# Performance work log

Measured on AMD Instinct MI355X. Metric: run time of the kernel, lower is better.

## Reference

```python
"""Bidirectional hybrid encoder trunk: interleaved multi-scale pooling mixer and bidirectional RWKV-7 time mixing, each wrapped by a macaron pair of half-step SwiGLU FFNs.

Layer i (pre-RMSNorm before every sub-layer, plain residual adds):
  h = h + 0.5 * SwiGLU_a(rms(h))
  h = h + Mixer_{i mod 2}(rms(h))   # 0: multi-scale pooling, 1: bidirectional RWKV-7
  h = h + 0.5 * SwiGLU_b(rms(h))
followed by one final RMSNorm.
Input x: (BATCH, SEQ, D_MODEL) float32. Output: (BATCH, SEQ, D_MODEL).
"""
import jax, jax.numpy as jnp
from jax import lax

D_MODEL = 2048
BATCH = 4
SEQ = 4096
DEPTH = 2

N_MIXERS = 2
N_POOL_LAYERS = (DEPTH + 1) // 2
N_RWKV_LAYERS = DEPTH // 2
D_FF = 5632
POOL_WINDOWS = (2, 4, 8, 16)
N_POOL_GROUPS = len(POOL_WINDOWS)
POOL_GROUP = D_MODEL // N_POOL_GROUPS
HEAD_SIZE = 64
N_HEADS = D_MODEL // HEAD_SIZE
D_DECAY_LORA = 96
D_AAA_LORA = 96
D_GATE_LORA = 256
N_DIRS = 2
RMS_EPS = 1e-6
GN_EPS = 64e-5


def rms_norm(x, g):
    xf = x.astype(jnp.float32)
    y = xf * lax.rsqrt(jnp.mean(xf * xf, axis=-1, keepdims=True) + RMS_EPS)
    return (y * g.astype(jnp.float32)).astype(x.dtype)


def swiglu(x, w_gate, w_up, w_down):
    return (jax.nn.silu(x @ w_gate) * (x @ w_up)) @ w_down


def pool_mixer(x, w_grp, scale):
    B, S, D = x.shape
    xf = x.astype(jnp.float32).reshape(B, S, N_POOL_GROUPS, POOL_GROUP)
    cs = jnp.concatenate([jnp.zeros_like(xf[:, :1]), jnp.cumsum(xf, axis=1)], axis=1)
    t = jnp.arange(S)
    outs = []
    for g, w in enumerate(POOL_WINDOWS):
        lo = jnp.clip(t - w // 2, 0, S)
        hi = jnp.clip(t - w // 2 + w, 0, S)
        csg = cs[:, :, g]
        win_sum = csg[:, hi] - csg[:, lo]
        cnt = (hi - lo).astype(jnp.float32)[None, :, None]
        outs.append(win_sum / cnt - xf[:, :, g])
    pooled = jnp.stack(outs, axis=2).astype(x.dtype)
    y = jnp.einsum('bsgc,gcd->bsgd', pooled, w_grp).reshape(B, S, D)
    return y * scale


def centred_shift_delta(x):
    zero = jnp.zeros_like(x[:, :1])
    prev = jnp.concatenate([zero, x[:, :-1]], axis=1)
    nxt = jnp.concatenate([x[:, 1:], zero], axis=1)
    return 0.5 * (prev + nxt) - x


def wkv7_scan(r, decay, k, v, a_vec, b, reverse):
    B, S, H, N = r.shape

    def step(state, inp):
        r_t, w_t, k_t, v_t, a_t, b_t = inp
        sa = jnp.einsum('bhij,bhj->bhi', state, a_t)
        state = (state * w_t[:, :, None, :] + sa[..., None] * b_t[:, :, None, :]
                 + v_t[..., None] * k_t[:, :, None, :])
        y = jnp.einsum('bhij,bhj->bhi', state, r_t)
        return state, y

    s0 = jnp.zeros((B, H, N, N), jnp.float32)
    xs = tuple(jnp.moveaxis(z, 1, 0) for z in (r, decay, k, v, a_vec, b))
    _, ys = lax.scan(step, s0, xs, reverse=reverse)
    return jnp.moveaxis(ys, 0, 1)


def rwkv7_bidir_mixer(x, mu, w_r, w_k, w_v, w_o, w0, w1, w2, a0, a1, a2, g1, g2,
                      k_k, k_a, r_k, ln_w, ln_b):
    B, S, D = x.shape
    f32 = jnp.float32
    heads = lambda z: z.astype(f32).reshape(B, S, N_HEADS, HEAD_SIZE)
    xx = centred_shift_delta(x)
    xr, xw, xk, xv, xa, xg = [x + xx * mu[i] for i in range(6)]
    r = xr @ w_r
    k = xk @ w_k
    v = xv @ w_v
    g = jax.nn.sigmoid(xg @ g1) @ g2
    kk = heads(k * k_k)
    kk = kk / jnp.maximum(jnp.sqrt(jnp.sum(kk * kk, axis=-1, keepdims=True)), 1e-12)
    rh, vh = heads(r), heads(v)
    y_sum = jnp.zeros((B, S, N_HEADS, HEAD_SIZE), f32)
    bonus = jnp.zeros((B, S, N_HEADS, HEAD_SIZE), f32)
    for d, rev in enumerate((False, True)):
        w_log = -jax.nn.softplus(-(w0[d] + jnp.tanh(xw @ w1[d]) @ w2[d]).astype(f32)) - 0.5
        decay = jnp.exp(-jnp.exp(w_log))
        a = jax.nn.sigmoid((a0[d] + (xa @ a1[d]) @ a2[d]).astype(f32))
        kd = heads(k.astype(f32) * (1.0 + (a - 1.0) * k_a.astype(f32)))
        ah = heads(a)
        y_sum = y_sum + wkv7_scan(rh, heads(decay), kd, vh, -kk, kk * ah, rev)
        bonus = bonus + jnp.sum(rh * kd * r_k.astype(f32), axis=-1, keepdims=True) * vh
    mean = jnp.mean(y_sum, axis=-1, keepdims=True)
    var = jnp.mean(jnp.square(y_sum - mean), axis=-1, keepdims=True)
    gn = ((y_sum - mean) * lax.rsqrt(var + GN_EPS)).reshape(B, S, D)
    gn = gn * ln_w.astype(f32) + ln_b.astype(f32)
    out = (gn + bonus.reshape(B, S, D)).astype(x.dtype) * g
    return out @ w_o


def setup_inputs(seed: int = 0) -> dict:
    key = jax.random.key(seed)
    ks = iter(jax.random.split(key, 48))
    nrm = lambda shape, s: jax.random.normal(next(ks), shape, jnp.float32) * s
    D, F, L, NP, NR = D_MODEL, D_FF, DEPTH, N_POOL_LAYERS, N_RWKV_LAYERS
    base_w0 = -6.5 + 5.0 * jnp.linspace(0.0, 1.0, D) ** 0.85
    return {
        'x': nrm((BATCH, SEQ, D), 1.0),
        'ffn1_norm': 1.0 + nrm((L, D), 0.05),
        'ffn1_gate': nrm((L, D, F), D ** -0.5),
        'ffn1_up': nrm((L, D, F), D ** -0.5),
        'ffn1_down': nrm((L, F, D), F ** -0.5),
        'mix_norm': 1.0 + nrm((L, D), 0.05),
        'ffn2_norm': 1.0 + nrm((L, D), 0.05),
        'ffn2_gate': nrm((L, D, F), D ** -0.5),
        'ffn2_up': nrm((L, D, F), D ** -0.5),
        'ffn2_down': nrm((L, F, D), F ** -0.5),
        'pool_w': nrm((NP, N_POOL_GROUPS, POOL_GROUP, POOL_GROUP), POOL_GROUP ** -0.5),
        'pool_scale': 1.0 + nrm((NP, D), 0.1),
        'rwkv_mu': jax.random.uniform(next(ks), (NR, 6, D), jnp.float32),
        'rwkv_wr': nrm((NR, D, D), D ** -0.5),
        'rwkv_wk': nrm((NR, D, D), D ** -0.5),
        'rwkv_wv': nrm((NR, D, D), D ** -0.5),
        'rwkv_wo': nrm((NR, D, D), D ** -0.5),
        'rwkv_w0': base_w0 + nrm((NR, N_DIRS, D), 0.1),
        'rwkv_w1': nrm((NR, N_DIRS, D, D_DECAY_LORA), 0.3 * D ** -0.5),
        'rwkv_w2': nrm((NR, N_DIRS, D_DECAY_LORA, D), 0.3 * D_DECAY_LORA ** -0.5),
        'rwkv_a0': nrm((NR, N_DIRS, D), 0.1),
        'rwkv_a1': nrm((NR, N_DIRS, D, D_AAA_LORA), D ** -0.5),
        'rwkv_a2': nrm((NR, N_DIRS, D_AAA_LORA, D), 0.3 * D_AAA_LORA ** -0.5),
        'rwkv_g1': nrm((NR, D, D_GATE_LORA), D ** -0.5),
        'rwkv_g2': nrm((NR, D_GATE_LORA, D), D_GATE_LORA ** -0.5),
        'rwkv_kk': 0.85 + nrm((NR, D), 0.05),
        'rwkv_ka': 1.0 + nrm((NR, D), 0.05),
        'rwkv_rk': nrm((NR, N_HEADS, HEAD_SIZE), 0.1),
        'rwkv_lnw': 1.0 + nrm((NR, D), 0.05),
        'rwkv_lnb': nrm((NR, D), 0.02),
        'final_norm': 1.0 + nrm((D,), 0.05),
    }


def reference(x, ffn1_norm, ffn1_gate, ffn1_up, ffn1_down, mix_norm,
              ffn2_norm, ffn2_gate, ffn2_up, ffn2_down, pool_w, pool_scale,
              rwkv_mu, rwkv_wr, rwkv_wk, rwkv_wv, rwkv_wo, rwkv_w0, rwkv_w1, rwkv_w2,
              rwkv_a0, rwkv_a1, rwkv_a2, rwkv_g1, rwkv_g2, rwkv_kk, rwkv_ka, rwkv_rk,
              rwkv_lnw, rwkv_lnb, final_norm):
    h = x
    for i in range(DEPTH):
        h = h + 0.5 * swiglu(rms_norm(h, ffn1_norm[i]), ffn1_gate[i], ffn1_up[i], ffn1_down[i])
        hn = rms_norm(h, mix_norm[i])
        j = i // N_MIXERS
        if i % N_MIXERS == 0:
            m = pool_mixer(hn, pool_w[j], pool_scale[j])
        else:
            m = rwkv7_bidir_mixer(hn, rwkv_mu[j], rwkv_wr[j], rwkv_wk[j], rwkv_wv[j], rwkv_wo[j],
                                  rwkv_w0[j], rwkv_w1[j], rwkv_w2[j], rwkv_a0[j], rwkv_a1[j],
                                  rwkv_a2[j], rwkv_g1[j], rwkv_g2[j], rwkv_kk[j], rwkv_ka[j],
                                  rwkv_rk[j], rwkv_lnw[j], rwkv_lnb[j])
        h = h + m
        h = h + 0.5 * swiglu(rms_norm(h, ffn2_norm[i]), ffn2_gate[i], ffn2_up[i], ffn2_down[i])
    return rms_norm(h, final_norm)
```

## Files before the change

### kernel.hip

```cpp
#include <hip/hip_runtime.h>
#include <hip/hip_cooperative_groups.h>
#include <cstdio>
namespace cg = cooperative_groups;

#ifndef REP_MASK
#define REP_MASK 0
#endif
#ifndef MK_SINGLE
#define MK_SINGLE 1
#endif

#define LAS __attribute__((address_space(3)))
typedef unsigned short bf16_t;
typedef short bf16x8 __attribute__((ext_vector_type(8)));
typedef float f32x4 __attribute__((ext_vector_type(4)));
typedef float f32x2 __attribute__((ext_vector_type(2)));
typedef unsigned u32x4 __attribute__((ext_vector_type(4)));
typedef unsigned u32x2 __attribute__((ext_vector_type(2)));
typedef _Float16 h8 __attribute__((ext_vector_type(8)));

constexpr int M_ = 16384, D_ = 2048, F_ = 5632, S_ = 4096, NH_ = 32;
constexpr int NPHASE = 21;
constexpr int LDS_BYTES = 131072 + 16;
constexpr size_t MiB = 1ull << 20;
constexpr size_t O_WRT = 0 * MiB, O_WKT = 8 * MiB, O_WVT = 16 * MiB, O_WOT = 24 * MiB, O_W1C = 32 * MiB, O_A1C = 33 * MiB, O_G1C = 34 * MiB;
constexpr size_t O_W2T0 = 35 * MiB, O_W2T1 = 36 * MiB, O_A2T0 = 37 * MiB, O_A2T1 = 38 * MiB, O_G2T = 39 * MiB, O_POOLT = 40 * MiB;
constexpr size_t O_BAR = 42 * MiB;
constexpr size_t O_XN = 70 * MiB;
constexpr size_t O_AGU = 134 * MiB, O_AD = 178 * MiB, O_BGU = 200 * MiB, O_BD = 244 * MiB;
constexpr size_t O_U = 266 * MiB;
constexpr size_t O_X6 = 70 * MiB;
constexpr size_t O_R = 454 * MiB, O_K = 518 * MiB, O_V = 582 * MiB, O_LW = 646 * MiB, O_LA = 654 * MiB, O_LG = 662 * MiB, O_BS = 670 * MiB;
constexpr size_t O_E0 = 70 * MiB, O_E1 = 134 * MiB, O_A0 = 198 * MiB, O_A1 = 262 * MiB, O_G = 326 * MiB, O_POST = 390 * MiB;
constexpr size_t WS_NEED = 674 * MiB;

struct Params {
    const float* in[31];
    float* out;
    unsigned char* ws;
    int ph_lo, ph_hi;
};

#define GAS __attribute__((address_space(1)))
__device__ __forceinline__ const float* pin(const Params& p, int i) { asm volatile("" : "+s"(i)); return p.in[i]; }
__device__ __forceinline__ unsigned cvt_pk_bf16(float lo, float hi) { unsigned r; asm volatile("v_cvt_pk_bf16_f32 %0, %1, %2" : "=v"(r) : "v"(lo), "v"(hi)); return r; }
__device__ __forceinline__ unsigned pk_h2(float a, float b) { auto h = __builtin_amdgcn_cvt_pkrtz(a, b); return __builtin_bit_cast(unsigned, h); }
__device__ __forceinline__ float bf_lo(unsigned w) { return __builtin_bit_cast(float, w << 16); }
__device__ __forceinline__ float bf_hi(unsigned w) { return __builtin_bit_cast(float, w & 0xffff0000u); }
template <int CTRL> __device__ __forceinline__ float dpp_f(float v) {
    return __builtin_bit_cast(float, __builtin_amdgcn_update_dpp(0, __builtin_bit_cast(int, v), CTRL, 0xF, 0xF, true));
}
__device__ __forceinline__ float red8(float v) { v += dpp_f<0xB1>(v); v += dpp_f<0x4E>(v); v += dpp_f<0x141>(v); return v; }
__device__ __forceinline__ float wave_sum(float v) {
    v += dpp_f<0xB1>(v); v += dpp_f<0x4E>(v); v += dpp_f<0x141>(v); v += dpp_f<0x140>(v);
    const int iv = __builtin_bit_cast(int, v);
    const float r0 = __builtin_bit_cast(float, __builtin_amdgcn_readlane(iv, 0)), r1 = __builtin_bit_cast(float, __builtin_amdgcn_readlane(iv, 16));
    const float r2 = __builtin_bit_cast(float, __builtin_amdgcn_readlane(iv, 32)), r3 = __builtin_bit_cast(float, __builtin_amdgcn_readlane(iv, 48));
    return (r0 + r1) + (r2 + r3);
}
__device__ __forceinline__ float sigmoidf_(float x) { return __builtin_amdgcn_rcpf(1.f + __expf(-x)); }
#define LDS_WAIT() asm volatile("s_waitcnt lgkmcnt(0)" ::: "memory")


#define XB_TMO      128
#define XB_XCNT(j)  (256  + 64 * (j))
#define XB_XSUB(j)  (1280 + 64 * (j))
#define XB_XGEN(j)  (2304 + 64 * (j))
#define XB_TOP      3328
#define XB_TOPGEN   3392
#define XCD_BAR_WORDS 3456
#define XB_SPIN_CAP (1u << 18)
__device__ __forceinline__ unsigned xb_ld(unsigned* p)              { return __hip_atomic_load(p, __ATOMIC_RELAXED, __HIP_MEMORY_SCOPE_AGENT); }
__device__ __forceinline__ unsigned xb_add(unsigned* p, unsigned v) { return __hip_atomic_fetch_add(p, v, __ATOMIC_RELAXED, __HIP_MEMORY_SCOPE_AGENT); }
__device__ __forceinline__ unsigned xb_xcc_id() { return (unsigned)__builtin_amdgcn_s_getreg((3 << 11) | 20) & 0xFu; }
#define XB_SPIN(cond, bar) do { unsigned _sp = 0; while (cond) { __builtin_amdgcn_s_sleep(1); \
    if ((++_sp & 255u) == 0u) { if (xb_ld(&(bar)[XB_TMO])) break; if (_sp > XB_SPIN_CAP) { atomicAdd(&(bar)[XB_TMO], 1u); break; } } } } while (0)
struct XcdBarrier { unsigned* bar; unsigned x; volatile LAS unsigned* st; };
__device__ __forceinline__ void xcd_barrier_complete(unsigned* bar, unsigned x, unsigned& nloc, unsigned& nx) {
    const unsigned G = gridDim.x;
    unsigned sum, cnt, mine, sp = 0u;
    for (;;) {
        sum = 0u; cnt = 0u; mine = 0u;
#pragma unroll
        for (unsigned j = 0; j < 16; ++j) { const unsigned c = xb_ld(&bar[XB_XCNT(j)]); sum += c; cnt += (c > 0u) ? 1u : 0u; mine = (j == x) ? c : mine; }
        if (sum == G) break;
        __builtin_amdgcn_s_sleep(1);
        if ((++sp & 255u) == 0u) { if (xb_ld(&bar[XB_TMO])) break; if (sp > XB_SPIN_CAP) { atomicAdd(&bar[XB_TMO], 1u); break; } }
    }
    nloc = mine > 0u ? mine : 1u; nx = cnt > 0u ? cnt : 1u;
}
__device__ __forceinline__ void xcd_barrier(const XcdBarrier& b, bool leader_thread) {
    asm volatile("s_waitcnt vmcnt(0)" ::: "memory");
    __syncthreads();
    if (leader_thread) {
        unsigned* bar = b.bar;
        __builtin_amdgcn_s_waitcnt(0);
        unsigned nloc = b.st[0], nx = b.st[1];
        if (nloc == 0u) { xcd_barrier_complete(bar, b.x, nloc, nx); b.st[0] = nloc; b.st[1] = nx; }
        const unsigned old = xb_add(&bar[XB_XSUB(b.x)], 1u);
        const unsigned gen = old / nloc;
        if (old + 1u == (gen + 1u) * nloc) {
            __builtin_amdgcn_fence(__ATOMIC_RELEASE, "agent");
            asm volatile("s_waitcnt vmcnt(0)" ::: "memory");
            const unsigned og = xb_add(&bar[XB_TOP], 1u);
            const unsigned tg = og / nx;
            if (og + 1u == (tg + 1u) * nx) xb_add(&bar[XB_TOPGEN], 1u);
            else XB_SPIN(xb_ld(&bar[XB_TOPGEN]) == tg, bar);
            __builtin_amdgcn_fence(__ATOMIC_ACQUIRE, "agent");
            xb_add(&bar[XB_XGEN(b.x)], 1u);
            asm volatile("s_waitcnt vmcnt(0)" ::: "memory");
        } else {
            XB_SPIN(xb_ld(&bar[XB_XGEN(b.x)]) == gen, bar);
            __builtin_amdgcn_fence(__ATOMIC_ACQUIRE, "agent");
            asm volatile("s_waitcnt vmcnt(0)" ::: "memory");
        }
    }
    __syncthreads();
}

__device__ __forceinline__ void tr_load(const float* src, int N, int k0, int n0, float (&v)[32], int lane) {
#pragma unroll
    for (int i = 0; i < 32; ++i) v[i] = src[(size_t)(k0 + 2 * i + (lane >> 5)) * N + n0 + (lane & 31)];
}
__device__ __forceinline__ void tr_store(const float (&v)[32], int k0, int n0, bf16_t* dst, int ldd, int mode, int row0, int col0, const float* scale, LAS float* scr, int lane) {
#pragma unroll
    for (int i = 0; i < 32; ++i) {
// ... 372 lines not shown
    unsigned char* ws;
    __device__ __forceinline__ void operator()(const f32x4 (&acc)[2][2][4][2], const Unit& u, int wr, int wc, int fr, int fq) const {
        const int job = u.job;
        const int row0 = u.pm * BM + wr * 64 + fr, col0 = u.pn * BM + wc * 32 + 8 * fq;
        const size_t obase = job == 0 ? O_R : (job == 1 ? O_K : (job == 2 ? O_V : (job == 3 ? O_LW : (job == 4 ? O_LA : O_LG))));
        const int ldc = job < 3 ? D_ : 256;
        unsigned short* outp = (unsigned short*)(ws + obase) + (size_t)row0 * ldc + col0;
        const float c0 = job == 3 ? 1.f : 0.f, c1 = job == 3 ? -2.f : 1.f, c2 = job == 3 ? 2.f : -1.f;
        const bool act = (job == 3) || (job == 5), f16 = job < 3;
#pragma unroll
        for (int ai = 0; ai < 2; ++ai)
#pragma unroll
            for (int m = 0; m < 4; ++m) {
                unsigned short* rowp = outp + (size_t)(ai * HALF + m * 16) * ldc;
#pragma unroll
                for (int bj = 0; bj < 2; ++bj) {
                    f32x4 v0 = acc[ai][bj][m][0], v1 = acc[ai][bj][m][1];
                    if (act) {
#pragma unroll
                        for (int j = 0; j < 4; ++j) { v0[j] = c0 + c1 * __builtin_amdgcn_rcpf(1.f + __expf(c2 * v0[j])); v1[j] = c0 + c1 * __builtin_amdgcn_rcpf(1.f + __expf(c2 * v1[j])); }
                    }
                    u32x4 w;
                    if (f16) { w.x = pk_h2(v0[0], v0[1]); w.y = pk_h2(v0[2], v0[3]); w.z = pk_h2(v1[0], v1[1]); w.w = pk_h2(v1[2], v1[3]); }
                    else { w.x = cvt_pk_bf16(v0[0], v0[1]); w.y = cvt_pk_bf16(v0[2], v0[3]); w.z = cvt_pk_bf16(v1[0], v1[1]); w.w = cvt_pk_bf16(v1[2], v1[3]); }
                    *(u32x4*)(rowp + bj * HALF) = w;
                }
            }
    }
};
struct EpiLora2 {
    static constexpr bool PERM = true;
    unsigned char* ws; const float* w0; const float* a0;
    __device__ __forceinline__ void operator()(const f32x4 (&acc)[2][2][4][2], const Unit& u, int wr, int wc, int fr, int fq) const {
        const int job = u.job;
        const int row0 = u.pm * BM + wr * 64 + fr, col0 = u.pn * BM + wc * 32 + 8 * fq;
        const size_t obase = job == 0 ? O_E0 : (job == 1 ? O_E1 : (job == 2 ? O_A0 : (job == 3 ? O_A1 : O_G)));
        unsigned short* outp = (unsigned short*)(ws + obase) + (size_t)row0 * D_ + col0;
        const float* bias = (job < 2 ? (w0 + (size_t)job * D_) : (a0 + (size_t)(job & 1) * D_)) + col0;
        const float osc = job < 2 ? 0.60653065971f : 1.f;
        const bool act = job < 4;
#pragma unroll
        for (int bj = 0; bj < 2; ++bj) {
            f32x4 b0 = (f32x4){0.f, 0.f, 0.f, 0.f}, b1 = b0;
            if (act) { b0 = *(const f32x4*)(bias + bj * HALF); b1 = *(const f32x4*)(bias + bj * HALF + 4); }
#pragma unroll
            for (int ai = 0; ai < 2; ++ai)
#pragma unroll
                for (int m = 0; m < 4; ++m) {
                    unsigned short* rowp = outp + (size_t)(ai * HALF + m * 16) * D_;
                    f32x4 v0 = acc[ai][bj][m][0] + b0, v1 = acc[ai][bj][m][1] + b1;
                    if (act) {
#pragma unroll
                        for (int j = 0; j < 4; ++j) { v0[j] = osc * sigmoidf_(v0[j]); v1[j] = osc * sigmoidf_(v1[j]); }
                    }
                    u32x4 w; w.x = pk_h2(v0[0], v0[1]); w.y = pk_h2(v0[2], v0[3]); w.z = pk_h2(v1[0], v1[1]); w.w = pk_h2(v1[2], v1[3]);
                    *(u32x4*)(rowp + bj * HALF) = w;
                    __builtin_amdgcn_sched_barrier(0);
                }
        }
    }
};

constexpr int SC_T = 32;
constexpr int SC_AV = 0, SC_WR = SC_T * 32 * 4, SC_W = 2 * SC_T * 32 * 4, SC_BK = SC_W + SC_T * 64 * 4, SC_V = SC_BK + SC_T * 64 * 4, SC_SC = SC_V + SC_T * 64 * 4, SC_Y = SC_SC + SC_T * 2 * 4, SC_A = SC_Y + SC_T * 64 * 4, SC_BUF = SC_A + SC_T * 64 * 4;
constexpr int SC_ZERO = 2 * SC_BUF;
typedef _Float16 half2_t __attribute__((ext_vector_type(2)));
__device__ __forceinline__ float dot2h(unsigned a, unsigned b, float c) { return __builtin_amdgcn_fdot2(__builtin_bit_cast(half2_t, a), __builtin_bit_cast(half2_t, b), c, false); }
__device__ __forceinline__ void red8x4(float& a, float& b, float& c, float& d) {
    asm volatile("s_nop 1\n\t"
                 "v_add_f32_dpp %0, %0, %0 quad_perm:[1,0,3,2] row_mask:0xf bank_mask:0xf\n\t"
                 "v_add_f32_dpp %1, %1, %1 quad_perm:[1,0,3,2] row_mask:0xf bank_mask:0xf\n\t"
                 "v_add_f32_dpp %2, %2, %2 quad_perm:[1,0,3,2] row_mask:0xf bank_mask:0xf\n\t"
                 "v_add_f32_dpp %3, %3, %3 quad_perm:[1,0,3,2] row_mask:0xf bank_mask:0xf\n\t"
                 "v_add_f32_dpp %0, %0, %0 quad_perm:[2,3,0,1] row_mask:0xf bank_mask:0xf\n\t"
                 "v_add_f32_dpp %1, %1, %1 quad_perm:[2,3,0,1] row_mask:0xf bank_mask:0xf\n\t"
                 "v_add_f32_dpp %2, %2, %2 quad_perm:[2,3,0,1] row_mask:0xf bank_mask:0xf\n\t"
                 "v_add_f32_dpp %3, %3, %3 quad_perm:[2,3,0,1] row_mask:0xf bank_mask:0xf\n\t"
                 "v_add_f32_dpp %0, %0, %0 row_half_mirror row_mask:0xf bank_mask:0xf\n\t"
                 "v_add_f32_dpp %1, %1, %1 row_half_mirror row_mask:0xf bank_mask:0xf\n\t"
                 "v_add_f32_dpp %2, %2, %2 row_half_mirror row_mask:0xf bank_mask:0xf\n\t"
                 "v_add_f32_dpp %3, %3, %3 row_half_mirror row_mask:0xf bank_mask:0xf"
                 : "+v"(a), "+v"(b), "+v"(c), "+v"(d));
}
#define SC_BARRIER() do { asm volatile("s_waitcnt lgkmcnt(0)" ::: "memory"); __builtin_amdgcn_s_barrier(); asm volatile("" ::: "memory"); } while (0)
__device__ __forceinline__ void scan_phase(const Params& p, unsigned char* ws, LAS unsigned char* lds, int tid, int lane, int wave, int bid, int nb) {
    const float* k_k = pin(p, 25); const float* k_a = pin(p, 26); const float* r_k = pin(p, 27);
    for (int chain = bid; chain < 256; chain += nb) {
        const int d = chain & 1, hh = (chain >> 1) & 31, b = chain >> 6;
        const unsigned short* Rg = (const unsigned short*)(ws + O_R);
        const unsigned short* Kg = (const unsigned short*)(ws + O_K);
        const unsigned short* Vg = (const unsigned short*)(ws + O_V);
        unsigned short* Eg = (unsigned short*)(ws + (d ? O_E1 : O_E0));
        const unsigned short* Ag = (const unsigned short*)(ws + (d ? O_A1 : O_A0));
        float* BSg = (float*)(ws + O_BS) + (size_t)d * M_ * NH_;
        __syncthreads();
        if (wave >= 4) {
            const int lid = tid - 256, s = lid >> 3, j0 = 8 * (lid & 7), ch = hh * 64 + j0;
            float kkc[8], kac[8], rkc[8];
#pragma unroll
            for (int i = 0; i < 8; ++i) { kkc[i] = k_k[ch + i]; kac[i] = k_a[ch + i]; rkc[i] = r_k[ch + i]; }
            if (lid < 32) ((LAS unsigned*)(lds + SC_ZERO))[lid] = 0u;
            h8 r8, k8, v8, e8, a8;
            { const int t = d ? (S_ - 1 - s) : s; const size_t off = ((size_t)b * S_ + t) * D_ + ch;
              r8 = *(const GAS h8*)(Rg + off); k8 = *(const GAS h8*)(Kg + off); v8 = *(const GAS h8*)(Vg + off); e8 = *(const GAS h8*)(Eg + off); a8 = *(const GAS h8*)(Ag + off); }
            for (int ci = -1; ci < S_ / SC_T; ++ci) {
                if (ci >= 1) {
                    const int cj = ci - 1; const int st = cj * SC_T + s; const int t = d ? (S_ - 1 - st) : st;
                    const LAS unsigned char* fb = lds + (cj & 1) * SC_BUF;
                    const LAS float* yb = (const LAS float*)(fb + SC_Y) + s * 64 + j0; const LAS float* ab = (const LAS float*)(fb + SC_A) + s * 64 + j0; const LAS float* vv = (const LAS float*)(fb + SC_V) + s * 64 + j0;
                    const f32x2 bk2 = *(const LAS f32x2*)((const LAS float*)(fb + SC_SC) + s * 2);
                    const f32x4 y0 = *(const LAS f32x4*)yb + *(const LAS f32x4*)ab * bk2.x + *(const LAS f32x4*)vv * bk2.y, y1 = *(const LAS f32x4*)(yb + 4) + *(const LAS f32x4*)(ab + 4) * bk2.x + *(const LAS f32x4*)(vv + 4) * bk2.y;
                    u32x4 w; w.x = cvt_pk_bf16(y0.x, y0.y); w.y = cvt_pk_bf16(y0.z, y0.w); w.z = cvt_pk_bf16(y1.x, y1.y); w.w = cvt_pk_bf16(y1.z, y1.w);
                    *(GAS u32x4*)(Eg + ((size_t)b * S_ + t) * D_ + ch) = w;
                }
                if (ci + 1 < S_ / SC_T) {
                    const int cj = ci + 1; const int st = cj * SC_T + s; const int t = d ? (S_ - 1 - st) : st;
                    const size_t m = (size_t)b * S_ + t;
                    h8 r8n = r8, k8n = k8, v8n = v8, e8n = e8, a8n = a8;
                    if (cj + 1 < S_ / SC_T) {
                        const int st2 = (cj + 1) * SC_T + s; const int t2 = d ? (S_ - 1 - st2) : st2; const size_t off2 = ((size_t)b * S_ + t2) * D_ + ch;
                        r8n = *(const GAS h8*)(Rg + off2); k8n = *(const GAS h8*)(Kg + off2); v8n = *(const GAS h8*)(Vg + off2); e8n = *(const GAS h8*)(Eg + off2); a8n = *(const GAS h8*)(Ag + off2);
                    }
                    float kk[8], ss = 0.f;
#pragma unroll
                    for (int i = 0; i < 8; ++i) { kk[i] = (float)k8[i] * kkc[i]; ss += kk[i] * kk[i]; }
                    ss = red8(ss);
                    const float inv = fminf(__builtin_amdgcn_rsqf(ss), 1e12f);
                    float av[8], wv[8], bb[8], kd[8], wrr[8], br = 0.f, kr = 0.f, bsum = 0.f;
#pragma unroll
                    for (int i = 0; i < 8; ++i) {
                        const float rr = (float)r8[i], kf = (float)k8[i], af = (float)a8[i];
                        kk[i] *= inv; av[i] = -kk[i]; wv[i] = __expf(-(float)e8[i]); bb[i] = kk[i] * af; kd[i] = kf * (1.f + (af - 1.f) * kac[i]); wrr[i] = wv[i] * rr;
                        br += bb[i] * rr; kr += kd[i] * rr; bsum += rr * kd[i] * rkc[i];
                    }
                    br = red8(br); kr = red8(kr); bsum = red8(bsum);
                    LAS unsigned char* buf = lds + (cj & 1) * SC_BUF;
                    *(LAS u32x4*)((LAS unsigned*)(buf + SC_AV) + s * 32 + (j0 >> 1)) = (u32x4){pk_h2(av[0], av[1]), pk_h2(av[2], av[3]), pk_h2(av[4], av[5]), pk_h2(av[6], av[7])};
                    *(LAS u32x4*)((LAS unsigned*)(buf + SC_WR) + s * 32 + (j0 >> 1)) = (u32x4){pk_h2(wrr[0], wrr[1]), pk_h2(wrr[2], wrr[3]), pk_h2(wrr[4], wrr[5]), pk_h2(wrr[6], wrr[7])};
                    { LAS float* wp = (LAS float*)(buf + SC_W) + s * 64 + j0;
                      *(LAS f32x4*)wp = (f32x4){wv[0], wv[1], wv[2], wv[3]}; *(LAS f32x4*)(wp + 4) = (f32x4){wv[4], wv[5], wv[6], wv[7]}; }
                    LAS unsigned* bkp = (LAS unsigned*)(buf + SC_BK) + s * 64 + j0;
                    *(LAS u32x4*)bkp = (u32x4){pk_h2(bb[0], kd[0]), pk_h2(bb[1], kd[1]), pk_h2(bb[2], kd[2]), pk_h2(bb[3], kd[3])};
                    *(LAS u32x4*)(bkp + 4) = (u32x4){pk_h2(bb[4], kd[4]), pk_h2(bb[5], kd[5]), pk_h2(bb[6], kd[6]), pk_h2(bb[7], kd[7])};
                    LAS float* vb = (LAS float*)(buf + SC_V) + s * 64 + j0;
                    *(LAS f32x4*)vb = (f32x4){(float)v8[0], (float)v8[1], (float)v8[2], (float)v8[3]}; *(LAS f32x4*)(vb + 4) = (f32x4){(float)v8[4], (float)v8[5], (float)v8[6], (float)v8[7]};
                    if ((lid & 7) == 0) { *(LAS f32x2*)((LAS float*)(buf + SC_SC) + s * 2) = (f32x2){br, kr}; *(GAS float*)(BSg + m * NH_ + hh) = bsum; }
                    r8 = r8n; k8 = k8n; v8 = v8n; e8 = e8n; a8 = a8n;
                }
                SC_BARRIER();
            }
            {
                const int cj = S_ / SC_T - 1; const int st = cj * SC_T + s; const int t = d ? (S_ - 1 - st) : st;
                const LAS unsigned char* fb = lds + (cj & 1) * SC_BUF;
                const LAS float* yb = (const LAS float*)(fb + SC_Y) + s * 64 + j0; const LAS float* ab = (const LAS float*)(fb + SC_A) + s * 64 + j0; const LAS float* vv = (const LAS float*)(fb + SC_V) + s * 64 + j0;
                const f32x2 bk2 = *(const LAS f32x2*)((const LAS float*)(fb + SC_SC) + s * 2);
                const f32x4 y0 = *(const LAS f32x4*)yb + *(const LAS f32x4*)ab * bk2.x + *(const LAS f32x4*)vv * bk2.y, y1 = *(const LAS f32x4*)(yb + 4) + *(const LAS f32x4*)(ab + 4) * bk2.x + *(const LAS f32x4*)(vv + 4) * bk2.y;
                u32x4 w; w.x = cvt_pk_bf16(y0.x, y0.y); w.y = cvt_pk_bf16(y0.z, y0.w); w.z = cvt_pk_bf16(y1.x, y1.y); w.w = cvt_pk_bf16(y1.z, y1.w);
                *(GAS u32x4*)(Eg + ((size_t)b * S_ + t) * D_ + ch) = w;
            }
        } else {
            const int rl = lane & 15, g = lane >> 4, row = 16 * wave + rl, m4 = rl & 3;
            f32x2 S[8];
#pragma unroll
            for (int q = 0; q < 8; ++q) S[q] = (f32x2){0.f, 0.f};
            SC_BARRIER();
            for (int ci = 0; ci < S_ / SC_T; ++ci) {
                const LAS unsigned char* buf = lds + (ci & 1) * SC_BUF;
                const LAS unsigned char* xb = (m4 == 0 ? buf + SC_AV : (m4 == 1 ? buf + SC_WR : lds + SC_ZERO)) + 16 * g;
                const int xs = m4 < 2 ? 128 : 0;
                const LAS float* wb = (const LAS float*)(buf + SC_W) + 8 * g;
                const LAS unsigned* bkb = (const LAS unsigned*)(buf + SC_BK) + 8 * g;
                const LAS float* vb = (const LAS float*)(buf + SC_V) + row;
                LAS float* yb = (LAS float*)(lds + (ci & 1) * SC_BUF + SC_Y) + row;
#define SC_LOAD(P, s) do { \
                    P##x1 = *(const LAS h8*)(xb + (s) * xs); P##x2 = *(const LAS h8*)(xb + (s) * xs + 64); \
                    P##w0 = *(const LAS f32x4*)(wb + (s) * 64); P##w1 = *(const LAS f32x4*)(wb + (s) * 64 + 4); P##w2 = *(const LAS f32x4*)(wb + (s) * 64 + 32); P##w3 = *(const LAS f32x4*)(wb + (s) * 64 + 36); \
                    P##k0 = *(const LAS u32x4*)(bkb + (s) * 64); P##k1 = *(const LAS u32x4*)(bkb + (s) * 64 + 4); P##k2 = *(const LAS u32x4*)(bkb + (s) * 64 + 32); P##k3 = *(const LAS u32x4*)(bkb + (s) * 64 + 36); \
                    P##v = *(vb + (s) * 64); } while (0)
#define SC_STEP(P, s) do { \
                    const u32x4 b1u = (u32x4){pk_h2(S[0].x, S[0].y), pk_h2(S[1].x, S[1].y), pk_h2(S[2].x, S[2].y), pk_h2(S[3].x, S[3].y)}; \
                    const u32x4 b2u = (u32x4){pk_h2(S[4].x, S[4].y), pk_h2(S[5].x, S[5].y), pk_h2(S[6].x, S[6].y), pk_h2(S[7].x, S[7].y)}; \
                    f32x4 acc = __builtin_amdgcn_mfma_f32_16x16x32_f16(P##x1, __builtin_bit_cast(h8, b1u), (f32x4){0.f, 0.f, 0.f, 0.f}, 0, 0, 0); \
                    acc = __builtin_amdgcn_mfma_f32_16x16x32_f16(P##x2, __builtin_bit_cast(h8, b2u), acc, 0, 0, 0); \
                    f32x2 t; \
                    const f32x2 t0 = S[0] * P##w0.xy, t1 = S[1] * P##w0.zw, t2 = S[2] * P##w1.xy, t3 = S[3] * P##w1.zw, t4 = S[4] * P##w2.xy, t5 = S[5] * P##w2.zw, t6 = S[6] * P##w3.xy, t7 = S[7] * P##w3.zw; \
                    const unsigned hh0 = pk_h2(acc[0], P##v); \
                    S[0].x = dot2h(hh0, P##k0.x, t0.x); S[0].y = dot2h(hh0, P##k0.y, t0.y); S[1].x = dot2h(hh0, P##k0.z, t1.x); S[1].y = dot2h(hh0, P##k0.w, t1.y); \
                    S[2].x = dot2h(hh0, P##k1.x, t2.x); S[2].y = dot2h(hh0, P##k1.y, t2.y); S[3].x = dot2h(hh0, P##k1.z, t3.x); S[3].y = dot2h(hh0, P##k1.w, t3.y); \
                    S[4].x = dot2h(hh0, P##k2.x, t4.x); S[4].y = dot2h(hh0, P##k2.y, t4.y); S[5].x = dot2h(hh0, P##k2.z, t5.x); S[5].y = dot2h(hh0, P##k2.w, t5.y); \
                    S[6].x = dot2h(hh0, P##k3.x, t6.x); S[6].y = dot2h(hh0, P##k3.y, t6.y); S[7].x = dot2h(hh0, P##k3.z, t7.x); S[7].y = dot2h(hh0, P##k3.w, t7.y); \
                    (void)t; if (g == 0) { *(yb + (s) * 64) = acc[1]; *(yb + (s) * 64 + SC_T * 64) = acc[0]; } } while (0)
                h8 Ax1, Ax2, Bx1, Bx2; f32x4 Aw0, Aw1, Aw2, Aw3, Bw0, Bw1, Bw2, Bw3; u32x4 Ak0, Ak1, Ak2, Ak3, Bk0, Bk1, Bk2, Bk3; float Av, Bv;
                SC_LOAD(A, 0);
                for (int s = 0; s < SC_T; s += 2) {
                    SC_LOAD(B, s + 1);
                    __builtin_amdgcn_sched_barrier(0);
                    SC_STEP(A, s);
                    __builtin_amdgcn_sched_barrier(0);
                    SC_LOAD(A, s + 2);
                    __builtin_amdgcn_sched_barrier(0);
                    SC_STEP(B, s + 1);
                    __builtin_amdgcn_sched_barrier(0);
                }
#undef SC_LOAD
#undef SC_STEP
                SC_BARRIER();
            }
        }
    }
}

__device__ __forceinline__ void post_phase(const Params& p, unsigned char* ws, int lane, int gw, int NGW) {
    const float* lnw = pin(p, 28); const float* lnb = pin(p, 29);
    const unsigned short* Y0 = (const unsigned short*)(ws + O_E0); const unsigned short* Y1 = (const unsigned short*)(ws + O_E1);
    const unsigned short* Vg = (const unsigned short*)(ws + O_V); const unsigned short* Gg = (const unsigned short*)(ws + O_G);
    const float* BS = (const float*)(ws + O_BS);
    unsigned short* P = (unsigned short*)(ws + O_POST);
    for (int m = gw; m < M_; m += NGW) {
#pragma unroll
        for (int j = 0; j < 4; ++j) {
            const int ch0 = 8 * (lane + 64 * j), head = ch0 >> 6;
            const size_t off = (size_t)m * D_ + ch0;
            const u32x4 a = *(const u32x4*)(Y0 + off), bq = *(const u32x4*)(Y1 + off);
            float ys[8];
            ys[0] = bf_lo(a.x) + bf_lo(bq.x); ys[1] = bf_hi(a.x) + bf_hi(bq.x); ys[2] = bf_lo(a.y) + bf_lo(bq.y); ys[3] = bf_hi(a.y) + bf_hi(bq.y);
            ys[4] = bf_lo(a.z) + bf_lo(bq.z); ys[5] = bf_hi(a.z) + bf_hi(bq.z); ys[6] = bf_lo(a.w) + bf_lo(bq.w); ys[7] = bf_hi(a.w) + bf_hi(bq.w);
            float s = 0.f;
#pragma unroll
            for (int i = 0; i < 8; ++i) s += ys[i];
            const float mean = red8(s) * (1.f / 64.f);
            float s2 = 0.f;
#pragma unroll
            for (int i = 0; i < 8; ++i) { ys[i] -= mean; s2 += ys[i] * ys[i]; }
            const float rs = rsqrtf(red8(s2) * (1.f / 64.f) + 64e-5f);
            const h8 v8 = *(const GAS h8*)(Vg + off), g8 = *(const h8*)(Gg + off);
            const f32x4 w0 = *(const f32x4*)(lnw + ch0), w1 = *(const f32x4*)(lnw + ch0 + 4), b0 = *(const f32x4*)(lnb + ch0), b1 = *(const f32x4*)(lnb + ch0 + 4);
            const float bsum = BS[(size_t)m * NH_ + head] + BS[(size_t)M_ * NH_ + (size_t)m * NH_ + head];
            float o[8];
#pragma unroll
            for (int i = 0; i < 8; ++i) {
                const float lw = i < 4 ? w0[i] : w1[i - 4], lb = i < 4 ? b0[i] : b1[i - 4];
                o[i] = (ys[i] * rs * lw + lb + bsum * (float)v8[i]) * (float)g8[i];
            }
            u32x4 w; w.x = cvt_pk_bf16(o[0], o[1]); w.y = cvt_pk_bf16(o[2], o[3]); w.z = cvt_pk_bf16(o[4], o[5]); w.w = cvt_pk_bf16(o[6], o[7]);
            *(u32x4*)(P + off) = w;
        }
    }
}

__device__ __forceinline__ void ffn_g1(unsigned char* ws, LAS unsigned char* lds, int tid, int bid, int nb, size_t o_gu) {
    SchedSimple S; S.A = (const char*)(ws + O_XN); S.Bt = (const char*)(ws + o_gu); S.nM = 64; S.nN = 44; S.G = nb; S.c = bid; S.poolmode = 0; S.wgm = 8;
    S.tstepA = (size_t)256 * D_ * 2; S.tstepB = (size_t)256 * D_ * 2;
    EpiSwiGLU E; E.U = (bf16_t*)(ws + O_U);
    gemm_phase(lds, tid, D_, D_, D_, S, E);
}
__device__ __forceinline__ void gemm_resid(unsigned char* ws, float* hout, LAS unsigned char* lds, int tid, int bid, int nb, size_t o_a, int lda, size_t o_bt, int K, int poolmode, const float* src, const float* colscale, float scale) {
    SchedSimple S; S.A = (const char*)(ws + o_a); S.Bt = (const char*)(ws + o_bt); S.nM = 64; S.nN = 8; S.G = nb; S.c = bid; S.poolmode = poolmode; S.wgm = 4;
    S.tstepA = (size_t)256 * lda * 2; S.tstepB = (size_t)256 * K * 2;
    EpiResid E; E.src = src; E.dst = hout; E.colscale = colscale; E.scale = scale;
    gemm_phase(lds, tid, K, lda, K, S, E);
}

__global__ void __launch_bounds__(512) mega(Params p) {
    extern __shared__ __attribute__((aligned(16))) unsigned char smem[];
    LAS unsigned char* lds = (LAS unsigned char*)smem;
    cg::grid_group grid = cg::this_grid();
    XcdBarrier xb;
    {
        volatile LAS unsigned* st = (volatile LAS unsigned*)(lds + 131072);
        if (threadIdx.x == 0) { st[0] = 0u; st[1] = 0u; }
        __syncthreads();
        xb.bar = (unsigned*)(p.ws + O_BAR); xb.x = xb_xcc_id(); xb.st = st;
        if (threadIdx.x == 0) (void)xb_add(&xb.bar[XB_XCNT(xb.x)], 1u);
    }
    constexpr int nb = 256;
    const int wid_s = __builtin_amdgcn_readfirstlane((int)(threadIdx.x >> 6));
#define PROLOG int m1_ = -1; asm volatile("" : "+s"(m1_)); int tid = wid_s * 64 + (int)__builtin_amdgcn_mbcnt_hi(m1_, __builtin_amdgcn_mbcnt_lo(m1_, 0)); int bid = blockIdx.x; asm volatile("" : "+s"(bid)); \
        const int lane = tid & 63, wave = tid >> 6; const int gw = bid * 8 + wave, NGW = nb * 8; LAS float* scr = (LAS float*)(lds + wave * 8704); \
        unsigned char* ws = p.ws; asm volatile("" : "+s"(ws)); float* h = p.out; asm volatile("" : "+s"(h)); (void)lane; (void)gw; (void)NGW; (void)scr; (void)h; (void)ws;
    for (int ph = p.ph_lo; ph < p.ph_hi; ++ph) {
#if REP_MASK
      const int nrep = ((REP_MASK >> ph) & 1) + 1;
      for (int rep = 0; rep < nrep; ++rep) {
        const float rsc = (rep == nrep - 1) ? 1.f : 0.f;
        if (rep) grid.sync();
#else
      { constexpr float rsc = 1.f;
#endif
        switch (ph) {
        case 0: { PROLOG
            norm_phase<false>(pin(p, 0), pin(p, 1), (bf16_t*)(ws + O_XN), nullptr, lane, gw, NGW);
            conv_ffn(pin(p, 2), pin(p, 3), pin(p, 4), (bf16_t*)(ws + O_AGU), (bf16_t*)(ws + O_AD), scr, lane, gw, NGW);
            conv_ffn(pin(p, 7), pin(p, 8), pin(p, 9), (bf16_t*)(ws + O_BGU), (bf16_t*)(ws + O_BD), scr, lane, gw, NGW);
            conv_rwkv(p, ws, scr, lane, gw, NGW);
        } break;
        case 1: { PROLOG
            ffn_g1(ws, lds, tid, bid, nb, O_AGU);
        } break;
        case 2: { PROLOG
            gemm_resid(ws, h, lds, tid, bid, nb, O_U, F_, O_AD, F_, 0, pin(p, 0), nullptr, 0.5f * rsc);
        } break;
        case 3: { PROLOG
            pool_prep_phase(h, pin(p, 5), (bf16_t*)(ws + O_XN), lds, tid, lane, wave, bid, nb);
            __syncthreads();
            conv_ffn(pin(p, 2) + (size_t)D_ * F_, pin(p, 3) + (size_t)D_ * F_, pin(p, 4) + (size_t)D_ * F_, (bf16_t*)(ws + O_AGU), (bf16_t*)(ws + O_AD), scr, lane, gw, NGW);
        } break;
        case 4: { PROLOG
            gemm_resid(ws, h, lds, tid, bid, nb, O_XN, D_, O_POOLT, 512, 1, h, pin(p, 11), 1.f * rsc);
        } break;
        case 5: { PROLOG
            norm_phase<false>(h, pin(p, 6), (bf16_t*)(ws + O_XN), nullptr, lane, gw, NGW);
        } break;
        case 6: { PROLOG
            ffn_g1(ws, lds, tid, bid, nb, O_BGU);
        } break;
        case 7: { PROLOG
            gemm_resid(ws, h, lds, tid, bid, nb, O_U, F_, O_BD, F_, 0, h, nullptr, 0.5f * rsc);
        } break;
// ... 90 lines not shown
```

Measured before the change: 6.306 ms.

## Rescale WKV scan by cumulative decay to drop per-step state multiply

Rewrites the RWKV-7 chunked scan so the per-step elementwise state decay is folded into the inputs. A prefix sum of the log-decay over each 8-step group is computed with shuffles, and a/b/k/r are prescaled by exp(±cumulative decay). The state is then multiplied by the group decay only once every 8 steps instead of every step, which removes the per-step W loads and multiplies from the MFMA inner loop. In exchange it adds extra exp calls in the producer waves, and exp(+cumsum) factors in fp16 risk overflow or precision loss. It also drops the address-space casts and the custom barrier macro in favour of generic pointers and __syncthreads.

New measurement: 6.203 ms. About the same (-1.6%).

```diff
diff --git a/kernel.hip b/kernel.hip
--- a/kernel.hip
+++ b/kernel.hip
@@ -41,7 +41,6 @@
     int ph_lo, ph_hi;
 };
 
-#define GAS __attribute__((address_space(1)))
 __device__ __forceinline__ const float* pin(const Params& p, int i) { asm volatile("" : "+s"(i)); return p.in[i]; }
 __device__ __forceinline__ unsigned cvt_pk_bf16(float lo, float hi) { unsigned r; asm volatile("v_cvt_pk_bf16_f32 %0, %1, %2" : "=v"(r) : "v"(lo), "v"(hi)); return r; }
 __device__ __forceinline__ unsigned pk_h2(float a, float b) { auto h = __builtin_amdgcn_cvt_pkrtz(a, b); return __builtin_bit_cast(unsigned, h); }
@@ -580,7 +579,6 @@
                  "v_add_f32_dpp %3, %3, %3 row_half_mirror row_mask:0xf bank_mask:0xf"
                  : "+v"(a), "+v"(b), "+v"(c), "+v"(d));
 }
-#define SC_BARRIER() do { asm volatile("s_waitcnt lgkmcnt(0)" ::: "memory"); __builtin_amdgcn_s_barrier(); asm volatile("" ::: "memory"); } while (0)
 __device__ __forceinline__ void scan_phase(const Params& p, unsigned char* ws, LAS unsigned char* lds, int tid, int lane, int wave, int bid, int nb) {
     const float* k_k = pin(p, 25); const float* k_a = pin(p, 26); const float* r_k = pin(p, 27);
     for (int chain = bid; chain < 256; chain += nb) {
@@ -600,7 +598,7 @@
             if (lid < 32) ((LAS unsigned*)(lds + SC_ZERO))[lid] = 0u;
             h8 r8, k8, v8, e8, a8;
             { const int t = d ? (S_ - 1 - s) : s; const size_t off = ((size_t)b * S_ + t) * D_ + ch;
-              r8 = *(const GAS h8*)(Rg + off); k8 = *(const GAS h8*)(Kg + off); v8 = *(const GAS h8*)(Vg + off); e8 = *(const GAS h8*)(Eg + off); a8 = *(const GAS h8*)(Ag + off); }
+              r8 = *(const h8*)(Rg + off); k8 = *(const h8*)(Kg + off); v8 = *(const h8*)(Vg + off); e8 = *(const h8*)(Eg + off); a8 = *(const h8*)(Ag + off); }
             for (int ci = -1; ci < S_ / SC_T; ++ci) {
                 if (ci >= 1) {
                     const int cj = ci - 1; const int st = cj * SC_T + s; const int t = d ? (S_ - 1 - st) : st;
@@ -609,7 +607,7 @@
                     const f32x2 bk2 = *(const LAS f32x2*)((const LAS float*)(fb + SC_SC) + s * 2);
                     const f32x4 y0 = *(const LAS f32x4*)yb + *(const LAS f32x4*)ab * bk2.x + *(const LAS f32x4*)vv * bk2.y, y1 = *(const LAS f32x4*)(yb + 4) + *(const LAS f32x4*)(ab + 4) * bk2.x + *(const LAS f32x4*)(vv + 4) * bk2.y;
                     u32x4 w; w.x = cvt_pk_bf16(y0.x, y0.y); w.y = cvt_pk_bf16(y0.z, y0.w); w.z = cvt_pk_bf16(y1.x, y1.y); w.w = cvt_pk_bf16(y1.z, y1.w);
-                    *(GAS u32x4*)(Eg + ((size_t)b * S_ + t) * D_ + ch) = w;
+                    *(u32x4*)(Eg + ((size_t)b * S_ + t) * D_ + ch) = w;
                 }
                 if (ci + 1 < S_ / SC_T) {
                     const int cj = ci + 1; const int st = cj * SC_T + s; const int t = d ? (S_ - 1 - st) : st;
@@ -617,35 +615,46 @@
                     h8 r8n = r8, k8n = k8, v8n = v8, e8n = e8, a8n = a8;
                     if (cj + 1 < S_ / SC_T) {
                         const int st2 = (cj + 1) * SC_T + s; const int t2 = d ? (S_ - 1 - st2) : st2; const size_t off2 = ((size_t)b * S_ + t2) * D_ + ch;
-                        r8n = *(const GAS h8*)(Rg + off2); k8n = *(const GAS h8*)(Kg + off2); v8n = *(const GAS h8*)(Vg + off2); e8n = *(const GAS h8*)(Eg + off2); a8n = *(const GAS h8*)(Ag + off2);
+                        r8n = *(const h8*)(Rg + off2); k8n = *(const h8*)(Kg + off2); v8n = *(const h8*)(Vg + off2); e8n = *(const h8*)(Eg + off2); a8n = *(const h8*)(Ag + off2);
                     }
                     float kk[8], ss = 0.f;
 #pragma unroll
                     for (int i = 0; i < 8; ++i) { kk[i] = (float)k8[i] * kkc[i]; ss += kk[i] * kk[i]; }
                     ss = red8(ss);
                     const float inv = fminf(__builtin_amdgcn_rsqf(ss), 1e12f);
+                    float ps[8];
+                    const int wl = lid & 63;
+#pragma unroll
+                    for (int i = 0; i < 8; ++i) ps[i] = (float)e8[i];
+#pragma unroll
+                    for (int dd = 8; dd < 64; dd <<= 1) {
+#pragma unroll
+                        for (int i = 0; i < 8; ++i) { const float tup = __shfl_up(ps[i], dd); ps[i] += (wl >= dd) ? tup : 0.f; }
+                    }
                     float av[8], wv[8], bb[8], kd[8], wrr[8], br = 0.f, kr = 0.f, bsum = 0.f;
 #pragma unroll
                     for (int i = 0; i < 8; ++i) {
-                        const float rr = (float)r8[i], kf = (float)k8[i], af = (float)a8[i];
-                        kk[i] *= inv; av[i] = -kk[i]; wv[i] = __expf(-(float)e8[i]); bb[i] = kk[i] * af; kd[i] = kf * (1.f + (af - 1.f) * kac[i]); wrr[i] = wv[i] * rr;
-                        br += bb[i] * rr; kr += kd[i] * rr; bsum += rr * kd[i] * rkc[i];
+                        const float rr = (float)r8[i], kf = (float)k8[i], af = (float)a8[i], ei = (float)e8[i];
+                        const float Pt = __expf(-ps[i]), Pm = __expf(ei - ps[i]), iP = __expf(ps[i]);
+                        kk[i] *= inv; const float bt = kk[i] * af, kt = kf * (1.f + (af - 1.f) * kac[i]);
+                        br += bt * rr; kr += kt * rr; bsum += rr * kt * rkc[i];
+                        av[i] = -kk[i] * Pm; wrr[i] = Pt * rr; bb[i] = bt * iP; kd[i] = kt * iP; wv[i] = Pt;
                     }
                     br = red8(br); kr = red8(kr); bsum = red8(bsum);
                     LAS unsigned char* buf = lds + (cj & 1) * SC_BUF;
                     *(LAS u32x4*)((LAS unsigned*)(buf + SC_AV) + s * 32 + (j0 >> 1)) = (u32x4){pk_h2(av[0], av[1]), pk_h2(av[2], av[3]), pk_h2(av[4], av[5]), pk_h2(av[6], av[7])};
                     *(LAS u32x4*)((LAS unsigned*)(buf + SC_WR) + s * 32 + (j0 >> 1)) = (u32x4){pk_h2(wrr[0], wrr[1]), pk_h2(wrr[2], wrr[3]), pk_h2(wrr[4], wrr[5]), pk_h2(wrr[6], wrr[7])};
-                    { LAS float* wp = (LAS float*)(buf + SC_W) + s * 64 + j0;
+                    if ((s & 7) == 7) { LAS float* wp = (LAS float*)(buf + SC_W) + (s >> 3) * 64 + j0;
                       *(LAS f32x4*)wp = (f32x4){wv[0], wv[1], wv[2], wv[3]}; *(LAS f32x4*)(wp + 4) = (f32x4){wv[4], wv[5], wv[6], wv[7]}; }
                     LAS unsigned* bkp = (LAS unsigned*)(buf + SC_BK) + s * 64 + j0;
                     *(LAS u32x4*)bkp = (u32x4){pk_h2(bb[0], kd[0]), pk_h2(bb[1], kd[1]), pk_h2(bb[2], kd[2]), pk_h2(bb[3], kd[3])};
                     *(LAS u32x4*)(bkp + 4) = (u32x4){pk_h2(bb[4], kd[4]), pk_h2(bb[5], kd[5]), pk_h2(bb[6], kd[6]), pk_h2(bb[7], kd[7])};
                     LAS float* vb = (LAS float*)(buf + SC_V) + s * 64 + j0;
                     *(LAS f32x4*)vb = (f32x4){(float)v8[0], (float)v8[1], (float)v8[2], (float)v8[3]}; *(LAS f32x4*)(vb + 4) = (f32x4){(float)v8[4], (float)v8[5], (float)v8[6], (float)v8[7]};
-                    if ((lid & 7) == 0) { *(LAS f32x2*)((LAS float*)(buf + SC_SC) + s * 2) = (f32x2){br, kr}; *(GAS float*)(BSg + m * NH_ + hh) = bsum; }
+                    if ((lid & 7) == 0) { *(LAS f32x2*)((LAS float*)(buf + SC_SC) + s * 2) = (f32x2){br, kr}; BSg[m * NH_ + hh] = bsum; }
                     r8 = r8n; k8 = k8n; v8 = v8n; e8 = e8n; a8 = a8n;
                 }
-                SC_BARRIER();
+                __syncthreads();
             }
             {
                 const int cj = S_ / SC_T - 1; const int st = cj * SC_T + s; const int t = d ? (S_ - 1 - st) : st;
@@ -654,14 +663,14 @@
                 const f32x2 bk2 = *(const LAS f32x2*)((const LAS float*)(fb + SC_SC) + s * 2);
                 const f32x4 y0 = *(const LAS f32x4*)yb + *(const LAS f32x4*)ab * bk2.x + *(const LAS f32x4*)vv * bk2.y, y1 = *(const LAS f32x4*)(yb + 4) + *(const LAS f32x4*)(ab + 4) * bk2.x + *(const LAS f32x4*)(vv + 4) * bk2.y;
                 u32x4 w; w.x = cvt_pk_bf16(y0.x, y0.y); w.y = cvt_pk_bf16(y0.z, y0.w); w.z = cvt_pk_bf16(y1.x, y1.y); w.w = cvt_pk_bf16(y1.z, y1.w);
-                *(GAS u32x4*)(Eg + ((size_t)b * S_ + t) * D_ + ch) = w;
+                *(u32x4*)(Eg + ((size_t)b * S_ + t) * D_ + ch) = w;
             }
         } else {
             const int rl = lane & 15, g = lane >> 4, row = 16 * wave + rl, m4 = rl & 3;
             f32x2 S[8];
 #pragma unroll
             for (int q = 0; q < 8; ++q) S[q] = (f32x2){0.f, 0.f};
-            SC_BARRIER();
+            __syncthreads();
             for (int ci = 0; ci < S_ / SC_T; ++ci) {
                 const LAS unsigned char* buf = lds + (ci & 1) * SC_BUF;
                 const LAS unsigned char* xb = (m4 == 0 ? buf + SC_AV : (m4 == 1 ? buf + SC_WR : lds + SC_ZERO)) + 16 * g;
@@ -672,8 +681,7 @@
                 LAS float* yb = (LAS float*)(lds + (ci & 1) * SC_BUF + SC_Y) + row;
 #define SC_LOAD(P, s) do { \
                     P##x1 = *(const LAS h8*)(xb + (s) * xs); P##x2 = *(const LAS h8*)(xb + (s) * xs + 64); \
-                    P##w0 = *(const LAS f32x4*)(wb + (s) * 64); P##w1 = *(const LAS f32x4*)(wb + (s) * 64 + 4); P##w2 = *(const LAS f32x4*)(wb + (s) * 64 + 32); P##w3 = *(const LAS f32x4*)(wb + (s) * 64 + 36); \
-                    P##k0 = *(const LAS u32x4*)(bkb + (s) * 64); P##k1 = *(const LAS u32x4*)(bkb + (s) * 64 + 4); P##k2 = *(const LAS u32x4*)(bkb + (s) * 64 + 32); P##k3 = *(const LAS u32x4*)(bkb + (s) * 64 + 36); \
+                                        P##k0 = *(const LAS u32x4*)(bkb + (s) * 64); P##k1 = *(const LAS u32x4*)(bkb + (s) * 64 + 4); P##k2 = *(const LAS u32x4*)(bkb + (s) * 64 + 32); P##k3 = *(const LAS u32x4*)(bkb + (s) * 64 + 36); \
                     P##v = *(vb + (s) * 64); } while (0)
 #define SC_STEP(P, s) do { \
                     const u32x4 b1u = (u32x4){pk_h2(S[0].x, S[0].y), pk_h2(S[1].x, S[1].y), pk_h2(S[2].x, S[2].y), pk_h2(S[3].x, S[3].y)}; \
@@ -681,14 +689,13 @@
                     f32x4 acc = __builtin_amdgcn_mfma_f32_16x16x32_f16(P##x1, __builtin_bit_cast(h8, b1u), (f32x4){0.f, 0.f, 0.f, 0.f}, 0, 0, 0); \
                     acc = __builtin_amdgcn_mfma_f32_16x16x32_f16(P##x2, __builtin_bit_cast(h8, b2u), acc, 0, 0, 0); \
                     f32x2 t; \
-                    const f32x2 t0 = S[0] * P##w0.xy, t1 = S[1] * P##w0.zw, t2 = S[2] * P##w1.xy, t3 = S[3] * P##w1.zw, t4 = S[4] * P##w2.xy, t5 = S[5] * P##w2.zw, t6 = S[6] * P##w3.xy, t7 = S[7] * P##w3.zw; \
                     const unsigned hh0 = pk_h2(acc[0], P##v); \
-                    S[0].x = dot2h(hh0, P##k0.x, t0.x); S[0].y = dot2h(hh0, P##k0.y, t0.y); S[1].x = dot2h(hh0, P##k0.z, t1.x); S[1].y = dot2h(hh0, P##k0.w, t1.y); \
-                    S[2].x = dot2h(hh0, P##k1.x, t2.x); S[2].y = dot2h(hh0, P##k1.y, t2.y); S[3].x = dot2h(hh0, P##k1.z, t3.x); S[3].y = dot2h(hh0, P##k1.w, t3.y); \
-                    S[4].x = dot2h(hh0, P##k2.x, t4.x); S[4].y = dot2h(hh0, P##k2.y, t4.y); S[5].x = dot2h(hh0, P##k2.z, t5.x); S[5].y = dot2h(hh0, P##k2.w, t5.y); \
-                    S[6].x = dot2h(hh0, P##k3.x, t6.x); S[6].y = dot2h(hh0, P##k3.y, t6.y); S[7].x = dot2h(hh0, P##k3.z, t7.x); S[7].y = dot2h(hh0, P##k3.w, t7.y); \
+                    S[0].x = dot2h(hh0, P##k0.x, S[0].x); S[0].y = dot2h(hh0, P##k0.y, S[0].y); S[1].x = dot2h(hh0, P##k0.z, S[1].x); S[1].y = dot2h(hh0, P##k0.w, S[1].y); \
+                    S[2].x = dot2h(hh0, P##k1.x, S[2].x); S[2].y = dot2h(hh0, P##k1.y, S[2].y); S[3].x = dot2h(hh0, P##k1.z, S[3].x); S[3].y = dot2h(hh0, P##k1.w, S[3].y); \
+                    S[4].x = dot2h(hh0, P##k2.x, S[4].x); S[4].y = dot2h(hh0, P##k2.y, S[4].y); S[5].x = dot2h(hh0, P##k2.z, S[5].x); S[5].y = dot2h(hh0, P##k2.w, S[5].y); \
+                    S[6].x = dot2h(hh0, P##k3.x, S[6].x); S[6].y = dot2h(hh0, P##k3.y, S[6].y); S[7].x = dot2h(hh0, P##k3.z, S[7].x); S[7].y = dot2h(hh0, P##k3.w, S[7].y); \
                     (void)t; if (g == 0) { *(yb + (s) * 64) = acc[1]; *(yb + (s) * 64 + SC_T * 64) = acc[0]; } } while (0)
-                h8 Ax1, Ax2, Bx1, Bx2; f32x4 Aw0, Aw1, Aw2, Aw3, Bw0, Bw1, Bw2, Bw3; u32x4 Ak0, Ak1, Ak2, Ak3, Bk0, Bk1, Bk2, Bk3; float Av, Bv;
+                h8 Ax1, Ax2, Bx1, Bx2; u32x4 Ak0, Ak1, Ak2, Ak3, Bk0, Bk1, Bk2, Bk3; float Av, Bv;
                 SC_LOAD(A, 0);
                 for (int s = 0; s < SC_T; s += 2) {
                     SC_LOAD(B, s + 1);
@@ -699,10 +706,15 @@
                     __builtin_amdgcn_sched_barrier(0);
                     SC_STEP(B, s + 1);
                     __builtin_amdgcn_sched_barrier(0);
+                    if ((s & 7) == 6) {
+                        const LAS float* pg = wb + ((s + 1) >> 3) * 64;
+                        const f32x4 p0 = *(const LAS f32x4*)pg, p1 = *(const LAS f32x4*)(pg + 4), p2 = *(const LAS f32x4*)(pg + 32), p3 = *(const LAS f32x4*)(pg + 36);
+                        S[0] *= p0.xy; S[1] *= p0.zw; S[2] *= p1.xy; S[3] *= p1.zw; S[4] *= p2.xy; S[5] *= p2.zw; S[6] *= p3.xy; S[7] *= p3.zw;
+                    }
                 }
 #undef SC_LOAD
 #undef SC_STEP
-                SC_BARRIER();
+                __syncthreads();
             }
         }
     }
@@ -731,7 +743,7 @@
 #pragma unroll
             for (int i = 0; i < 8; ++i) { ys[i] -= mean; s2 += ys[i] * ys[i]; }
             const float rs = rsqrtf(red8(s2) * (1.f / 64.f) + 64e-5f);
-            const h8 v8 = *(const GAS h8*)(Vg + off), g8 = *(const h8*)(Gg + off);
+            const h8 v8 = *(const h8*)(Vg + off), g8 = *(const h8*)(Gg + off);
             const f32x4 w0 = *(const f32x4*)(lnw + ch0), w1 = *(const f32x4*)(lnw + ch0 + 4), b0 = *(const f32x4*)(lnb + ch0), b1 = *(const f32x4*)(lnb + ch0 + 4);
             const float bsum = BS[(size_t)m * NH_ + head] + BS[(size_t)M_ * NH_ + (size_t)m * NH_ + head];
             float o[8];
```
